# Kernel tuning notes

Measured on AMD Instinct MI355X. Metric: run time of the kernel, lower is better.

## Reference

```python
import math
import jax, jax.numpy as jnp
from jax import lax

D_MODEL = 1024
BATCH = 8
SEQ = 2048
DEPTH = 2
DEC_BATCH = 128
DEC_SEQ = 8

N_MIXERS = 2
N_A = (DEPTH + 1) // 2
N_B = DEPTH // 2
HGRN_HEADS = 8
HGRN_DK = 128
HGRN_DV = D_MODEL // HGRN_HEADS
MLSTM_HEADS = 8
MLSTM_DV = D_MODEL // MLSTM_HEADS
MLSTM_DK = MLSTM_DV // 2
D_FF = 4 * D_MODEL
CHUNK = 64
GATE_SOFTCAP = 15.0
EPS = 1e-6


F32 = jnp.float32


def rmsnorm(x, w):
    x32 = x.astype(F32)
    y = x32 * lax.rsqrt(jnp.mean(x32 * x32, axis=-1, keepdims=True) + EPS)
    return (y * w.astype(F32)).astype(x.dtype)


def head_rmsnorm(o, w):
    H, d = o.shape[-2], o.shape[-1]
    return o * lax.rsqrt(jnp.mean(o * o, axis=-1, keepdims=True) + EPS) * w.astype(F32).reshape(H, d)


def softcap(x, cap):
    return cap * jnp.tanh(x / cap)


def _to_chunks(a, L):
    B, T, H, d = a.shape
    return a.reshape(B, T // L, L, H, d).transpose(1, 0, 3, 2, 4)


def _from_chunks(a):
    NC, B, H, L, d = a.shape
    return a.transpose(1, 0, 3, 2, 4).reshape(B, NC * L, H, d)


def hgrn2_recurrence(q, k, v, log_f, S0):
    T = q.shape[1]
    L = math.gcd(T, CHUNK)
    causal = jnp.tril(jnp.ones((L, L), dtype=bool))

    def step(S, inp):
        qc, kc, vc, fc = inp
        b = jnp.cumsum(fc, axis=2)
        diff = b[:, :, :, None, :] - b[:, :, None, :, :]
        decay = jnp.exp(jnp.where(causal[:, :, None], diff, -jnp.inf))
        A = jnp.einsum('bhtd,bhsd,bhtsd->bhts', qc, kc, decay)
        o = jnp.einsum('bhts,bhsv->bhtv', A, vc) + jnp.einsum('bhtd,bhdv->bhtv', qc * jnp.exp(b), S)
        bL = b[:, :, -1:, :]
        S_new = jnp.exp(bL[:, :, 0, :, None]) * S + jnp.einsum('bhsd,bhsv->bhdv', kc * jnp.exp(bL - b), vc)
        return S_new, o

    S_T, o = lax.scan(step, S0, (_to_chunks(q, L), _to_chunks(k, L), _to_chunks(v, L), _to_chunks(log_f, L)))
    return _from_chunks(o), S_T


def hgrn2_mixer(h, S0, w_in, lb, out_norm_w, w_out):
    B, T, _ = h.shape
    hk = HGRN_HEADS * HGRN_DK
    hv = HGRN_HEADS * HGRN_DV
    proj = h @ w_in
    q, f, i, g = jnp.split(proj, [hk, 2 * hk, 2 * hk + hv], axis=-1)
    forget = lb + (1.0 - lb) * jax.nn.sigmoid(f.astype(F32))
    log_f = jnp.log(forget)
    k = 1.0 - forget
    shp = lambda a, d: a.reshape(B, T, HGRN_HEADS, d)
    o, S_T = hgrn2_recurrence(shp(jax.nn.silu(q.astype(F32)), HGRN_DK), shp(k, HGRN_DK),
                              shp(i.astype(F32), HGRN_DV), shp(log_f, HGRN_DK), S0.astype(F32))
    o = head_rmsnorm(o, out_norm_w) * shp(jax.nn.silu(g.astype(F32)), HGRN_DV)
    out = o.reshape(B, T, hv).astype(h.dtype) @ w_out
    return out, S_T.astype(S0.dtype)


def mlstm_recurrence(q, k, v, log_i, log_f, C0, n0, m0):
    T = q.shape[1]
    L = math.gcd(T, CHUNK)
    causal = jnp.tril(jnp.ones((L, L), dtype=bool))

    def step(carry, inp):
        C, n, m = carry
        qc, kc, vc, ic, fc = inp
        ic = ic[..., 0]
        fc = fc[..., 0]
        b = jnp.cumsum(fc, axis=-1)
        logw = jnp.where(causal, b[..., :, None] - b[..., None, :] + ic[..., None, :], -jnp.inf)
        inter = b + m[..., None]
        m_t = jnp.maximum(inter, jnp.max(logw, axis=-1))
        w_intra = jnp.exp(logw - m_t[..., None])
        w_inter = jnp.exp(inter - m_t)
        s = jnp.einsum('bhtd,bhsd->bhts', qc, kc) * w_intra
        num = jnp.einsum('bhts,bhsv->bhtv', s, vc) + w_inter[..., None] * jnp.einsum('bhtd,bhdv->bhtv', qc, C)
        den = jnp.sum(s, axis=-1) + w_inter * jnp.einsum('bhtd,bhd->bht', qc, n)
        h = num / jnp.maximum(jnp.abs(den), jnp.exp(-m_t))[..., None]
        bL = b[..., -1]
        g = bL[..., None] - b + ic
        m_new = jnp.maximum(bL + m, jnp.max(g, axis=-1))
        ws = jnp.exp(g - m_new[..., None])
        wc = jnp.exp(bL + m - m_new)
        C_new = wc[..., None, None] * C + jnp.einsum('bhs,bhsd,bhsv->bhdv', ws, kc, vc)
        n_new = wc[..., None] * n + jnp.einsum('bhs,bhsd->bhd', ws, kc)
        return (C_new, n_new, m_new), h

    (C_T, n_T, m_T), h = lax.scan(
        step, (C0, n0, m0),
        (_to_chunks(q, L), _to_chunks(k, L), _to_chunks(v, L),
         _to_chunks(log_i[..., None], L), _to_chunks(log_f[..., None], L)))
    return _from_chunks(h), C_T, n_T, m_T


def mlstm_mixer(h, C0, n0, m0, w_in, gate_bias, out_norm_w, w_out):
    B, T, _ = h.shape
    H = MLSTM_HEADS
    qk = H * MLSTM_DK
    hv = H * MLSTM_DV
    proj = (h @ w_in).astype(F32)
    q, k, v, o, gi, gf = jnp.split(proj, [qk, 2 * qk, 2 * qk + hv, 2 * qk + 2 * hv, 2 * qk + 2 * hv + H], axis=-1)
    gb = gate_bias.astype(F32)
    log_i = softcap(gi + gb[:H], GATE_SOFTCAP)
    log_f = jax.nn.log_sigmoid(softcap(gf + gb[H:], GATE_SOFTCAP))
    q = q * (MLSTM_DK ** -0.5)
    hh, C_T, n_T, m_T = mlstm_recurrence(
        q.reshape(B, T, H, MLSTM_DK), k.reshape(B, T, H, MLSTM_DK), v.reshape(B, T, H, MLSTM_DV),
        log_i, log_f, C0.astype(F32), n0.astype(F32), m0.astype(F32))
    hh = head_rmsnorm(hh, out_norm_w) * jax.nn.sigmoid(o).reshape(B, T, H, MLSTM_DV)
    out = hh.reshape(B, T, hv).astype(h.dtype) @ w_out
    return out, C_T.astype(C0.dtype), n_T.astype(n0.dtype), m_T.astype(m0.dtype)


def sqrelu_mlp(x, w_up, w_down):
    return jnp.square(jax.nn.relu(x @ w_up)) @ w_down


def trunk(x, S_in, C_in, n_in, m_in, norm_mixer_w, norm_ffn_w, hgrn_w_in, hgrn_lower_bound_logits,
          hgrn_out_norm_w, hgrn_w_out, mlstm_w_in, mlstm_gate_bias, mlstm_out_norm_w, mlstm_w_out,
          ffn_w_up, ffn_w_down, final_norm_w):
    lower_bounds = jnp.cumsum(jax.nn.softmax(hgrn_lower_bound_logits.astype(F32), axis=0), axis=0)
    S_out, C_out, n_out, m_out = [], [], [], []
    for layer in range(DEPTH):
        hn = rmsnorm(x, norm_mixer_w[layer])
        j = layer // N_MIXERS
        if layer % N_MIXERS == 0:
            out, S = hgrn2_mixer(hn, S_in[j], hgrn_w_in[j], lower_bounds[layer], hgrn_out_norm_w[j], hgrn_w_out[j])
            S_out.append(S)
        else:
            out, C, n, m = mlstm_mixer(hn, C_in[j], n_in[j], m_in[j], mlstm_w_in[j], mlstm_gate_bias[j],
                                       mlstm_out_norm_w[j], mlstm_w_out[j])
            C_out.append(C)
            n_out.append(n)
            m_out.append(m)
        x = x + out
        x = x + sqrelu_mlp(rmsnorm(x, norm_ffn_w[layer]), ffn_w_up[layer], ffn_w_down[layer])
    y = rmsnorm(x, final_norm_w)
    return y, jnp.stack(S_out), jnp.stack(C_out), jnp.stack(n_out), jnp.stack(m_out)


def setup_inputs(seed: int = 0) -> dict:
    key = jax.random.key(seed)
    ks = jax.random.split(key, 24)
    nrm = lambda k, shape, s: jax.random.normal(k, shape, F32) * s
    hk = HGRN_HEADS * HGRN_DK
    hv = HGRN_HEADS * HGRN_DV
    qk = MLSTM_HEADS * MLSTM_DK
    mv = MLSTM_HEADS * MLSTM_DV
    H = MLSTM_HEADS
    gate_bias = jnp.concatenate([
        nrm(ks[10], (N_B, H), 0.1),
        3.0 + 3.0 * jax.random.uniform(ks[11], (N_B, H), F32)], axis=-1)
    return {
        "x_prompt": nrm(ks[0], (BATCH, SEQ, D_MODEL), 1.0),
        "x_sample": nrm(ks[1], (DEC_BATCH, DEC_SEQ, D_MODEL), 1.0),
        "state_hgrn_S": nrm(ks[2], (N_A, DEC_BATCH, HGRN_HEADS, HGRN_DK, HGRN_DV), 0.5),
        "state_mlstm_C": nrm(ks[3], (N_B, DEC_BATCH, MLSTM_HEADS, MLSTM_DK, MLSTM_DV), 0.3),
        "state_mlstm_n": nrm(ks[4], (N_B, DEC_BATCH, MLSTM_HEADS, MLSTM_DK), 0.3),
        "state_mlstm_m": jax.random.uniform(ks[5], (N_B, DEC_BATCH, MLSTM_HEADS), F32, -2.0, 2.0),
        "norm_mixer_w": 1.0 + nrm(ks[6], (DEPTH, D_MODEL), 0.02),
        "norm_ffn_w": 1.0 + nrm(ks[7], (DEPTH, D_MODEL), 0.02),
        "hgrn_w_in": nrm(ks[8], (N_A, D_MODEL, 2 * hk + 2 * hv), D_MODEL ** -0.5),
        "hgrn_lower_bound_logits": nrm(ks[9], (DEPTH + 1, hk), 0.1),
        "hgrn_out_norm_w": 1.0 + nrm(ks[12], (N_A, hv), 0.02),
        "hgrn_w_out": nrm(ks[13], (N_A, hv, D_MODEL), hv ** -0.5),
        "mlstm_w_in": nrm(ks[14], (N_B, D_MODEL, 2 * qk + 2 * mv + 2 * H), D_MODEL ** -0.5),
        "mlstm_gate_bias": gate_bias,
        "mlstm_out_norm_w": 1.0 + nrm(ks[15], (N_B, mv), 0.02),
        "mlstm_w_out": nrm(ks[16], (N_B, mv, D_MODEL), mv ** -0.5),
        "ffn_w_up": nrm(ks[17], (DEPTH, D_MODEL, D_FF), D_MODEL ** -0.5),
        "ffn_w_down": nrm(ks[18], (DEPTH, D_FF, D_MODEL), D_FF ** -0.5),
        "final_norm_w": 1.0 + nrm(ks[19], (D_MODEL,), 0.02),
    }


def reference(x_prompt, x_sample, state_hgrn_S, state_mlstm_C, state_mlstm_n, state_mlstm_m,
              norm_mixer_w, norm_ffn_w, hgrn_w_in, hgrn_lower_bound_logits, hgrn_out_norm_w, hgrn_w_out,
              mlstm_w_in, mlstm_gate_bias, mlstm_out_norm_w, mlstm_w_out, ffn_w_up, ffn_w_down, final_norm_w):
    Bp = x_prompt.shape[0]
    S0 = jnp.zeros((N_A, Bp) + state_hgrn_S.shape[2:], state_hgrn_S.dtype)
    C0 = jnp.zeros((N_B, Bp) + state_mlstm_C.shape[2:], state_mlstm_C.dtype)
    n0 = jnp.zeros((N_B, Bp) + state_mlstm_n.shape[2:], state_mlstm_n.dtype)
    m0 = jnp.zeros((N_B, Bp) + state_mlstm_m.shape[2:], state_mlstm_m.dtype)
    y_prompt, S_p, C_p, n_p, m_p = trunk(
        x_prompt, S0, C0, n0, m0, norm_mixer_w, norm_ffn_w, hgrn_w_in, hgrn_lower_bound_logits,
        hgrn_out_norm_w, hgrn_w_out, mlstm_w_in, mlstm_gate_bias, mlstm_out_norm_w, mlstm_w_out,
        ffn_w_up, ffn_w_down, final_norm_w)
    y_sample, S_s, C_s, n_s, m_s = trunk(
        x_sample, state_hgrn_S, state_mlstm_C, state_mlstm_n, state_mlstm_m, norm_mixer_w, norm_ffn_w,
        hgrn_w_in, hgrn_lower_bound_logits, hgrn_out_norm_w, hgrn_w_out, mlstm_w_in, mlstm_gate_bias,
        mlstm_out_norm_w, mlstm_w_out, ffn_w_up, ffn_w_down, final_norm_w)
    return (y_prompt, y_sample, S_p, C_p, n_p, m_p, S_s, C_s, n_s, m_s)
```

## Files before the change

### kernel.hip

```cpp
#include <hip/hip_runtime.h>
#include <cstdio>
#include <cstdint>
#include <cmath>
namespace pg8 {
#define PG8_LAS __attribute__((address_space(3)))
typedef unsigned short bf16_t;
typedef short bf16x8 __attribute__((ext_vector_type(8)));
typedef float f32x4 __attribute__((ext_vector_type(4)));
typedef unsigned u32x4 __attribute__((ext_vector_type(4)));
constexpr int BM = 256, BK = 64, HALF = 128, HTB = HALF * BK * 2  , STAGE_BYTES = 8 * HTB, NXCD = 8, WGM = 8;

__host__ __device__ __forceinline__ int lds_byte(int r, int c) { const int st = (r >> 4) * 2 + (c >> 5), rr = r & 15, cc = c & 31, ob = rr * 64 + cc * 2; return st * 1024 + (ob ^ (((ob >> 9) & 1) << 5)); }
__host__ __device__ __forceinline__ void stage_rc(int b, int& R, int& C) { const int st = b / 1024, sb = b % 1024, swz = sb ^ (((sb >> 9) & 1) << 5); R = (st >> 1) * 16 + swz / 64; C = (st & 1) * 32 + (swz % 64) / 2; }
__host__ __device__ __forceinline__ int perm32(int rho) { const int n = rho >> 4, i = rho & 15; return 8 * (i >> 2) + 4 * n + (i & 3); }

struct Unit { int pm, pn; };
struct Gemm { const bf16_t* A; const bf16_t* Bt; int M, N, K; };

struct StaticOrder {
    int nM, nN, nwg, G, c;
    __host__ __device__ void init(int M, int N, int G_, int c_) { nM = M / BM; nN = N / BM; nwg = nM * nN; G = G_; c = c_; }
    __host__ __device__ bool next(int i, Unit& u) const {
        const long L = (long)i * G + c; if (L >= nwg) return false;
        int wgid = (int)L; { const int q = nwg / NXCD, r = nwg % NXCD, xcd = wgid % NXCD, off = wgid / NXCD; wgid = (xcd < r ? xcd * (q + 1) : r * (q + 1) + (xcd - r) * q) + off; }
// ... 125 lines not shown
    __device__ __forceinline__ void operator()(const f32x4 (&acc)[2][2][4][2], const Unit& u, int wr, int wc, int fr, int fq) const {
        const int pn = u.pn;
        if (pn < 2) run<0>(acc, u, wr, wc, fr, fq); else if (pn < 4) run<1>(acc, u, wr, wc, fr, fq); else if (pn < 8) run<2>(acc, u, wr, wc, fr, fq); else if (pn < 12) run<3>(acc, u, wr, wc, fr, fq); else gates(acc, u, wr, wc, fr, fq);
    }
    __device__ __forceinline__ void extra(const f32x4 (&accE)[2], const Unit& u, int wr, int wc, int fr, int fq) const {
        const int pn = u.pn, row = XROW0 + 16 * u.pm + fr;
        const float rs = rsqrtf(ss[row] * (1.0f / 1024.0f) + NORM_EPS);
        float x[8];
#pragma unroll
        for (int j = 0; j < 8; ++j) x[j] = accE[j >> 2][j & 3] * rs;
        if (pn == 12) {
            if (wr != 0 || wc != 0 || fq >= 2) return;
#pragma unroll
            for (int j = 0; j < 8; ++j) { const float y2 = (x[j] + gb[8 * fq + j]) * (2.0f / 15.0f); const float z = 15.0f - 30.0f * __builtin_amdgcn_rcpf(__expf(y2) + 1.0f); x[j] = fq == 0 ? z : -__logf(1.0f + __expf(-z)); }
            float* o = GT + (size_t)row * 16 + 8 * fq;
            *(f32x4*)o = (f32x4){x[0], x[1], x[2], x[3]}; *(f32x4*)(o + 4) = (f32x4){x[4], x[5], x[6], x[7]};
            return;
        }
        const int grp = pn < 2 ? 0 : pn < 4 ? 1 : pn < 8 ? 2 : 3, tb = grp == 0 ? 0 : grp == 1 ? 2 : grp == 2 ? 4 : 8, ld = grp < 2 ? 512 : 1024;
        const int gc0 = (pn - tb) * BM + wr * HALF + wc * 32 + 8 * fq;
        bf16_t* dst = grp == 0 ? Qm : grp == 1 ? Km : grp == 2 ? Vm : Om;
        if (grp == 0) {
#pragma unroll
            for (int j = 0; j < 8; ++j) x[j] *= 0.125f;
        }
        if (grp == 3) {
#pragma unroll
            for (int j = 0; j < 8; ++j) x[j] = sigm(x[j]);
        }
        u32x4 w; w.x = pkbf(x[0], x[1]); w.y = pkbf(x[2], x[3]); w.z = pkbf(x[4], x[5]); w.w = pkbf(x[6], x[7]);
        *(u32x4*)(dst + (size_t)row * ld + gc0) = w;
    }
};

struct EpiUp {
    static constexpr bool PERM = true, AFTER_DRAIN = false;
    bf16_t* U; const float* ss;
    __device__ __forceinline__ void operator()(const f32x4 (&acc)[2][2][4][2], const Unit& u, int wr, int wc, int fr, int fq) const {
        const int row0 = u.pm * BM + wr * 64 + fr, c0 = u.pn * BM + wc * 32 + 8 * fq;
#pragma unroll
        for (int ai = 0; ai < 2; ++ai)
#pragma unroll
            for (int m = 0; m < 4; ++m) { const int row = row0 + ai * HALF + m * 16; const float rs = rsqrtf(ss[row] * (1.0f / 1024.0f) + NORM_EPS);
                bf16_t* rowp = U + (size_t)row * 4096 + c0;
#pragma unroll
                for (int bj = 0; bj < 2; ++bj) { float x[8];
#pragma unroll
                    for (int n = 0; n < 2; ++n)
#pragma unroll
                        for (int j = 0; j < 4; ++j) { const float a = fmaxf(acc[ai][bj][m][n][j] * rs, 0.0f); x[4 * n + j] = a * a; }
                    u32x4 w; w.x = pkbf(x[0], x[1]); w.y = pkbf(x[2], x[3]); w.z = pkbf(x[4], x[5]); w.w = pkbf(x[6], x[7]);
                    *(u32x4*)(rowp + bj * HALF) = w; } }
    }
    __device__ __forceinline__ void extra(const f32x4 (&accE)[2], const Unit& u, int wr, int wc, int fr, int fq) const {
        const int row = XROW0 + 16 * u.pm + fr, c0 = u.pn * BM + wr * HALF + wc * 32 + 8 * fq;
        const float rs = rsqrtf(ss[row] * (1.0f / 1024.0f) + NORM_EPS);
        float x[8];
#pragma unroll
        for (int j = 0; j < 8; ++j) { const float a = fmaxf(accE[j >> 2][j & 3] * rs, 0.0f); x[j] = a * a; }
        u32x4 w; w.x = pkbf(x[0], x[1]); w.y = pkbf(x[2], x[3]); w.z = pkbf(x[4], x[5]); w.w = pkbf(x[6], x[7]);
        *(u32x4*)(U + (size_t)row * 4096 + c0) = w;
    }
};

struct EpiDummy {
    static constexpr bool PERM = true, AFTER_DRAIN = false;
    bf16_t* O;
    __device__ __forceinline__ void operator()(const f32x4 (&acc)[2][2][4][2], const Unit& u, int wr, int wc, int fr, int fq) const {
        const int row0 = u.pm * BM + wr * 64 + fr, c0 = u.pn * BM + wc * 32 + 8 * fq;
#pragma unroll
        for (int ai = 0; ai < 2; ++ai)
#pragma unroll
            for (int m = 0; m < 4; ++m) { bf16_t* rowp = O + (size_t)(row0 + ai * HALF + m * 16) * 1024 + c0;
#pragma unroll
                for (int bj = 0; bj < 2; ++bj) { u32x4 w; w.x = pkbf(acc[ai][bj][m][0][0], acc[ai][bj][m][0][1]); w.y = pkbf(acc[ai][bj][m][0][2], acc[ai][bj][m][0][3]); w.z = pkbf(acc[ai][bj][m][1][0], acc[ai][bj][m][1][1]); w.w = pkbf(acc[ai][bj][m][1][2], acc[ai][bj][m][1][3]);
                    *(u32x4*)(rowp + bj * HALF) = w; } }
    }
    __device__ __forceinline__ void extra(const f32x4 (&accE)[2], const Unit& u, int wr, int wc, int fr, int fq) const {
        const int row = XROW0 + 16 * u.pm + fr, c0 = u.pn * BM + wr * HALF + wc * 32 + 8 * fq;
        u32x4 w; w.x = pkbf(accE[0][0], accE[0][1]); w.y = pkbf(accE[0][2], accE[0][3]); w.z = pkbf(accE[1][0], accE[1][1]); w.w = pkbf(accE[1][2], accE[1][3]);
        *(u32x4*)(O + (size_t)row * 1024 + c0) = w;
    }
};
struct EpiResid {
    static constexpr bool PERM = false, AFTER_DRAIN = false;
    const float* base0; const float* base1; float* X; bf16_t* Xb; float* ssq;
    __device__ __forceinline__ void operator()(const f32x4 (&acc)[2][2][4][2], const Unit& u, int wr, int wc, int fr, int fq) const {
        const int row0 = u.pm * BM + wr * 64 + fr, c0 = u.pn * BM + wc * 32 + 4 * fq;
        const float* bs = u.pm < 64 ? base0 : base1 - (size_t)16384 * 1024;
#pragma unroll
        for (int ai = 0; ai < 2; ++ai)
#pragma unroll
            for (int m = 0; m < 4; ++m) { const int row = row0 + ai * HALF + m * 16; const size_t off = (size_t)row * 1024 + c0; float s = 0.f;
#pragma unroll
                for (int bj = 0; bj < 2; ++bj)
#pragma unroll
                    for (int n = 0; n < 2; ++n) { const f32x4 b = *(const f32x4*)(bs + off + bj * HALF + n * 16); const f32x4 v = b + acc[ai][bj][m][n];
                        *(f32x4*)(X + off + bj * HALF + n * 16) = v; u32x2 w; w.x = pkbf(v[0], v[1]); w.y = pkbf(v[2], v[3]); *(u32x2*)(Xb + off + bj * HALF + n * 16) = w;
                        s += (v[0] * v[0] + v[1] * v[1]) + (v[2] * v[2] + v[3] * v[3]); }
                s += __shfl_xor(s, 16); s += __shfl_xor(s, 32);
                if (fq == 0) atomicAdd(ssq + row, s); }
    }
    __device__ __forceinline__ void extra(const f32x4 (&accE)[2], const Unit& u, int wr, int wc, int fr, int fq) const {
        const int row = XROW0 + 16 * u.pm + fr, c0 = u.pn * BM + wr * HALF + wc * 32 + 4 * fq;
        const float* bs = base1 - (size_t)XROW0 * 1024; const size_t off = (size_t)row * 1024 + c0; float s = 0.f;
#pragma unroll
        for (int n = 0; n < 2; ++n) { const f32x4 b = *(const f32x4*)(bs + off + n * 16); const f32x4 v = b + accE[n];
            *(f32x4*)(X + off + n * 16) = v; u32x2 w; w.x = pkbf(v[0], v[1]); w.y = pkbf(v[2], v[3]); *(u32x2*)(Xb + off + n * 16) = w;
            s += (v[0] * v[0] + v[1] * v[1]) + (v[2] * v[2] + v[3] * v[3]); }
        s += __shfl_xor(s, 16); s += __shfl_xor(s, 32);
        if (fq == 0) atomicAdd(ssq + row, s);
    }
};
template <class Epi, class Sched, bool ALIGN_EPI = false, bool SP2 = false>
__device__ __forceinline__ void gemm_phase(PG8_LAS unsigned char* lds, const Gemm g, const Sched& S, const Epi& E) {
    const int tid = threadIdx.x, wid = __builtin_amdgcn_readfirstlane(tid >> 6), lane = tid & 63, wr = wid >> 2, wc = wid & 3, fr = lane & 15, fq = lane >> 4;
    const int K = g.K, nt = K / BK;
    unsigned voffA[2], voffB[2];
#pragma unroll
    for (int i = 0; i < 2; ++i) { int R, C; stage_rc(tid * 16 + i * 8192, R, C); const int Rb = Epi::PERM ? ((R & ~31) + perm32(R & 31)) : R;
        voffA[i] = (unsigned)(R * K + C) * 2u; voffB[i] = (unsigned)(Rb * K + C) * 2u; }
    const size_t kstep = (size_t)(BK * 2);
    const size_t hstep = (size_t)HALF * K * 2;
    const size_t tstep = 2 * hstep;
    const unsigned ldsw = (unsigned)wid * 1024u;
    const int aoff = lds_byte(wr * 64 + fr, fq * 8), boff = lds_byte(wc * 32 + fr, fq * 8);
#define PG8_SA(b, h) (((b) * 2 + (h)) * HTB)
#define PG8_SB(b, h) ((4 + (b) * 2 + (h)) * HTB)
#define PG8_STAGE(bufoff, gbase, voff) do { _Pragma("unroll") for (int _i = 0; _i < 2; ++_i) \
        __builtin_amdgcn_global_load_lds((const unsigned*)((const char*)(gbase) + (voff)[_i]), (PG8_LAS unsigned*)(lds + (bufoff) + ldsw + _i * 8192), 16, 0, 0); } while (0)
#define PG8_LDA(dst, b, h) do { _Pragma("unroll") for (int m = 0; m < 4; ++m) _Pragma("unroll") for (int k = 0; k < 2; ++k) dst[m][k] = *(const PG8_LAS bf16x8*)(lds + PG8_SA(b, h) + aoff + m * 2048 + k * 1024); } while (0)
#define PG8_LDB(dst, b, h) do { _Pragma("unroll") for (int n = 0; n < 2; ++n) _Pragma("unroll") for (int k = 0; k < 2; ++k) dst[n][k] = *(const PG8_LAS bf16x8*)(lds + PG8_SB(b, h) + boff + n * 2048 + k * 1024); } while (0)
#define PG8_MMA(ai, bj, At, Bt) do { __builtin_amdgcn_s_setprio(1); _Pragma("unroll") for (int m = 0; m < 4; ++m) _Pragma("unroll") for (int n = 0; n < 2; ++n) _Pragma("unroll") for (int k = 0; k < 2; ++k) \
        acc[ai][bj][m][n] = __builtin_amdgcn_mfma_f32_16x16x32_bf16(Bt[n][k], At[m][k], acc[ai][bj][m][n], 0, 0, 0); __builtin_amdgcn_s_setprio(0); } while (0)
#define PG8_WAIT_V(n) asm volatile("s_waitcnt vmcnt(" #n ")" ::: "memory")
#define PG8_WAIT_L(n) asm volatile("s_waitcnt lgkmcnt(" #n ")" ::: "memory")
#define PG8_BAR __builtin_amdgcn_s_barrier()
#define PG8_SCHED __builtin_amdgcn_sched_barrier(0)
    Unit cur, nxt; int ui = 0;
    if (!S.next(0, cur)) return;
    f32x4 acc[2][2][4][2];
#pragma unroll
    for (int a = 0; a < 2; ++a)
#pragma unroll
        for (int b = 0; b < 2; ++b)
#pragma unroll
            for (int m = 0; m < 4; ++m)
#pragma unroll
                for (int n = 0; n < 2; ++n) acc[a][b][m][n] = (f32x4){0.f, 0.f, 0.f, 0.f};
    bf16x8 At[4][2], B0[2][2], B1[2][2];
    const char* cA = (const char*)g.A + (size_t)cur.pm * tstep; const char* cB = (const char*)g.Bt + (size_t)cur.pn * tstep;
    S.a_ready(cur);
    if constexpr (SP2) {
        PG8_STAGE(PG8_SB(0, 0), cB, voffB); PG8_STAGE(PG8_SB(0, 1), cB + hstep, voffB); PG8_STAGE(PG8_SA(0, 0), cA, voffA); PG8_STAGE(PG8_SA(0, 1), cA + hstep, voffA);
        if (wr == 1) PG8_BAR;
        PG8_WAIT_V(2); PG8_BAR;
        PG8_STAGE(PG8_SB(1, 0), cB + kstep, voffB); PG8_STAGE(PG8_SA(1, 0), cA + kstep, voffA); PG8_STAGE(PG8_SB(1, 1), cB + hstep + kstep, voffB);
        PG8_WAIT_V(6); PG8_BAR;
    } else {
        PG8_STAGE(PG8_SB(0, 0), cB, voffB); PG8_STAGE(PG8_SA(0, 0), cA, voffA); PG8_STAGE(PG8_SB(0, 1), cB + hstep, voffB); PG8_STAGE(PG8_SA(0, 1), cA + hstep, voffA);
        if (wr == 1) PG8_BAR;
        PG8_WAIT_V(4); PG8_BAR;
        PG8_STAGE(PG8_SB(1, 0), cB + kstep, voffB); PG8_STAGE(PG8_SA(1, 0), cA + kstep, voffA); PG8_STAGE(PG8_SB(1, 1), cB + hstep + kstep, voffB);
        PG8_WAIT_V(6); PG8_BAR;
    }
    for (;;) {
        const bool has_next = S.next(ui + 1, nxt);
        const char* nA = has_next ? (const char*)g.A + (size_t)nxt.pm * tstep : cA; const char* nB = has_next ? (const char*)g.Bt + (size_t)nxt.pn * tstep : cB;
        for (int t = 0; t < nt; t += 2) {
            const bool last = (t == nt - 2);
            const char* a1 = cA + (size_t)(t + 1) * kstep;
            const char* a2 = last ? nA : cA + (size_t)(t + 2) * kstep; const char* b2 = last ? nB : cB + (size_t)(t + 2) * kstep;
            const char* a3 = a2 + kstep; const char* b3 = b2 + kstep;
            if (last && has_next) S.a_ready(nxt);
            if constexpr (SP2) {
            PG8_LDB(B0, 0, 0); PG8_LDB(B1, 0, 1); PG8_SCHED; PG8_LDA(At, 0, 0); PG8_STAGE(PG8_SA(1, 1), a1 + hstep, voffA);
            PG8_WAIT_V(8); PG8_WAIT_L(0); PG8_BAR; PG8_MMA(0, 0, At, B0); PG8_MMA(0, 1, At, B1); PG8_BAR; PG8_SCHED;
            PG8_LDA(At, 0, 1); PG8_STAGE(PG8_SB(0, 0), b2, voffB); PG8_STAGE(PG8_SB(0, 1), b2 + hstep, voffB); PG8_STAGE(PG8_SA(0, 0), a2, voffA);
            PG8_WAIT_V(8); PG8_WAIT_L(0); PG8_BAR; PG8_MMA(1, 0, At, B0); PG8_MMA(1, 1, At, B1); PG8_BAR; PG8_SCHED;
            PG8_LDB(B0, 1, 0); PG8_LDB(B1, 1, 1); PG8_SCHED; PG8_LDA(At, 1, 0); PG8_STAGE(PG8_SA(0, 1), a2 + hstep, voffA);
            PG8_WAIT_V(8); PG8_WAIT_L(0); PG8_BAR; PG8_MMA(0, 0, At, B0); PG8_MMA(0, 1, At, B1); PG8_BAR; PG8_SCHED;
            PG8_LDA(At, 1, 1); PG8_STAGE(PG8_SB(1, 0), b3, voffB); PG8_STAGE(PG8_SB(1, 1), b3 + hstep, voffB); PG8_STAGE(PG8_SA(1, 0), a3, voffA);
            PG8_WAIT_V(8); PG8_WAIT_L(0); PG8_BAR; PG8_MMA(1, 0, At, B0); PG8_MMA(1, 1, At, B1); PG8_BAR; PG8_SCHED;
            } else {
            PG8_LDB(B0, 0, 0); PG8_SCHED; PG8_LDA(At, 0, 0); PG8_STAGE(PG8_SA(1, 1), a1 + hstep, voffA);
            PG8_WAIT_L(8); PG8_BAR; PG8_WAIT_L(0); PG8_MMA(0, 0, At, B0); PG8_BAR; PG8_SCHED;
            PG8_LDB(B1, 0, 1); PG8_STAGE(PG8_SB(0, 0), b2, voffB);
            PG8_BAR; PG8_WAIT_L(0); PG8_MMA(0, 1, At, B1); PG8_BAR;
            PG8_LDA(At, 0, 1); PG8_STAGE(PG8_SA(0, 0), a2, voffA);
            PG8_BAR; PG8_WAIT_L(0); PG8_MMA(1, 0, At, B0); PG8_BAR; PG8_SCHED;
            PG8_STAGE(PG8_SB(0, 1), b2 + hstep, voffB);
            PG8_WAIT_V(6); PG8_BAR; PG8_MMA(1, 1, At, B1); PG8_BAR;
// ... 657 lines not shown
        const f32x4 v0 = *(const f32x4*)(basep + off) + x0, v1 = *(const f32x4*)(basep + off + 4) + x1;
        *(f32x4*)(X + off) = v0; *(f32x4*)(X + off + 4) = v1;
        *(v4u*)(Xb + off) = (v4u){pk2(v0[0], v0[1]), pk2(v0[2], v0[3]), pk2(v1[0], v1[1]), pk2(v1[2], v1[3])};
        float sq = (v0[0] * v0[0] + v0[1] * v0[1]) + (v0[2] * v0[2] + v0[3] * v0[3]) + (v1[0] * v1[0] + v1[1] * v1[1]) + (v1[2] * v1[2] + v1[3] * v1[3]);
        sq += __shfl_xor(sq, 1); sq += __shfl_xor(sq, 2); sq += __shfl_xor(sq, 4);
        if (cg == 0) atomicAdd(ssq + R0 + row, sq); }
}
struct Args { const float* in[19]; float* out; unsigned char* ws; int ph_lo, ph_hi, li, pad; };
#ifndef PG8_SP2
#define PG8_SP2 true
#endif
#ifndef PG8_ALIGN
#define PG8_ALIGN true
#endif
__global__ void __launch_bounds__(NWAVES * 64, 2) trunk_fwd(Args args) {
    extern __shared__ __attribute__((aligned(16))) unsigned char lds_raw[];
    LAS unsigned char* lds = (LAS unsigned char*)lds_raw;
    volatile LAS unsigned* MISC = (volatile LAS unsigned*)(lds + MISC_OFF);
    const int tid = threadIdx.x, lane = tid & 63, wave = __builtin_amdgcn_readfirstlane(tid >> 6);
    const int G = gridDim.x, bx = blockIdx.x;
    unsigned char* ws = args.ws; float* out = args.out;
    gu32* ctl = (gu32*)(ws + WS_CTL);
    float* SS = (float*)(ws + WS_SS); float* LB = (float*)(ws + WS_LB);
    bf16* Win0 = (bf16*)(ws + WS_WIN0); bf16* Wout0 = (bf16*)(ws + WS_WOUT0); bf16* Wup0 = (bf16*)(ws + WS_WUP0); bf16* Wdn0 = (bf16*)(ws + WS_WDN0);
    bf16* Win1 = (bf16*)(ws + WS_WIN1); bf16* Wout1 = (bf16*)(ws + WS_WOUT1); bf16* Wup1 = (bf16*)(ws + WS_WUP1); bf16* Wdn1 = (bf16*)(ws + WS_WDN1);
    bf16* Xb = (bf16*)(ws + WS_XB); bf16* U = (bf16*)(ws + WS_ACT);
    bf16* Qb = (bf16*)(ws + WS_Q); bf16* LFb = (bf16*)(ws + WS_LF); bf16* Vb = (bf16*)(ws + WS_V); bf16* Gb = (bf16*)(ws + WS_G);
    bf16* Qm = (bf16*)(ws + WS_QM); bf16* Km = (bf16*)(ws + WS_KM); bf16* Vm = (bf16*)(ws + WS_VM); bf16* Om = (bf16*)(ws + WS_OM); float* GTg = (float*)(ws + WS_GT);
    float* X = out + OUT_Y;
    for (int u = tid; u < (LDS_BYTES - LDSCTL_OFF) / 4; u += NWAVES * 64) ((LAS unsigned*)(lds + LDSCTL_OFF))[u] = 0u;
    __syncthreads();
    XcdBarrier bar; bar.bar = (unsigned*)(ctl + CW_BAR); bar.x = 0; bar.st = nullptr;
    if (MK_N_LAUNCHES == 1) bar = xcd_barrier_post((unsigned*)(ctl + CW_BAR), MISC + 8);
    const int lo = args.ph_lo, hi = args.ph_hi;
#define IN(k) (lo <= (k) && (k) < hi)
#define SEAM(k) do { if (IN(k) && IN((k) + 1)) xcd_barrier(bar); } while (0)

    if (IN(0)) {
        LAS float* scr = (LAS float*)(lds + wave * 16384);
        const int gw = bx * NWAVES + wave, NGW = G * NWAVES;
        constexpr int I0 = 16 * 128, I1 = 16 * 32, I2 = 16 * 128, I3 = 64 * 32, I4 = 16 * 97, I5 = I1, I6 = I2, I7 = I3, NITEMS = I0 + I1 + I2 + I3 + I4 + I5 + I6 + I7;
        for (int it = gw; it < NITEMS; it += NGW) {
            int r = it;
            if (r < I0) { p0_transpose_item(args.in[8], 1024, 4096, args.in[6], Win0, scr, r, lane); continue; } r -= I0;
            if (r < I1) { p0_transpose_item(args.in[11], 1024, 1024, nullptr, Wout0, scr, r, lane); continue; } r -= I1;
            if (r < I2) { p0_transpose_item(args.in[16], 1024, 4096, args.in[7], Wup0, scr, r, lane); continue; } r -= I2;
            if (r < I3) { p0_transpose_item(args.in[17], 4096, 1024, nullptr, Wdn0, scr, r, lane); continue; } r -= I3;
            if (r < I4) { p0_transpose_item(args.in[12], 1024, NIN1, args.in[6] + 1024, Win1, scr, r, lane); continue; } r -= I4;
            if (r < I5) { p0_transpose_item(args.in[15], 1024, 1024, nullptr, Wout1, scr, r, lane); continue; } r -= I5;
            if (r < I6) { p0_transpose_item(args.in[16] + (size_t)1024 * 4096, 1024, 4096, args.in[7] + 1024, Wup1, scr, r, lane); continue; } r -= I6;
            p0_transpose_item(args.in[17] + (size_t)4096 * 1024, 4096, 1024, nullptr, Wdn1, scr, r, lane);
        }
        for (int m = gw; m < MROWS; m += NGW) {
            const float* xr = m < MP ? args.in[0] + (size_t)m * 1024 : args.in[1] + (size_t)(m - MP) * 1024;
            f32x4 v[4]; float s = 0.f;
#pragma unroll
            for (int j = 0; j < 4; ++j) { v[j] = *((const f32x4*)xr + lane + 64 * j); s += (v[j][0] * v[j][0] + v[j][1] * v[j][1]) + (v[j][2] * v[j][2] + v[j][3] * v[j][3]); }
            s = wave_sum(s); if (lane == 0) SS[m] = s;
#pragma unroll
            for (int j = 0; j < 4; ++j) *((v2u*)(Xb + (size_t)m * 1024) + lane + 64 * j) = (v2u){pk2(v[j][0], v[j][1]), pk2(v[j][2], v[j][3])};
        }
        if (bx == 0) for (int d = tid; d < 1024; d += NWAVES * 64) { const float l0 = args.in[9][d], l1 = args.in[9][1024 + d], l2 = args.in[9][2048 + d]; const float mx = fmaxf(l0, fmaxf(l1, l2));
            const float e0 = expf(l0 - mx), e1 = expf(l1 - mx), e2 = expf(l2 - mx); LB[d] = e0 / (e0 + e1 + e2); }
    }
    SEAM(0);
    if (IN(1)) { pg8::Gemm g{Xb, Win0, MP, 4096, 1024}; pg8::StaticOrder S; S.init(MP, 4096, G, bx);
        pg8::EpiHgrnIn E{Qb, LFb, Vb, Gb, SS, LB};
        pg8::gemm_phase_x<pg8::EpiHgrnIn, pg8::StaticOrder>(lds, g, MP, S, E); }
    SEAM(1);
    if (IN(2)) {
        float* Escr = (float*)(ws + WS_XB); float* Dscr = (float*)(ws + WS_XB + 16 * MiB);
        for (int it = bx; it < 192; it += G) hgrn_seg_item<true>(lds, (it / 3) >> 3, (it / 3) & 7, it % 3, Qb, LFb, Vb, Gb, Qb, args.in[10], Escr, Dscr, out + OUT_SP);
        for (int it = bx; it < 768; it += G) hgrn_sample_item(lds, it >> 3, it & 7, Qb, LFb, Vb, Gb, Qb, args.in[10], args.in[2], out + OUT_SS);
        if (G == 256) { if (bx >= 192) for (int it = 768 + (bx - 192) * 4; it < 772 + (bx - 192) * 4; ++it) hgrn_sample_item(lds, it >> 3, it & 7, Qb, LFb, Vb, Gb, Qb, args.in[10], args.in[2], out + OUT_SS); }
        else for (int it = 768 + bx; it < 1024; it += G) hgrn_sample_item(lds, it >> 3, it & 7, Qb, LFb, Vb, Gb, Qb, args.in[10], args.in[2], out + OUT_SS);
    }
    SEAM(2);
    if (IN(3)) {
        float* Escr = (float*)(ws + WS_XB); float* Dscr = (float*)(ws + WS_XB + 16 * MiB);
        for (int it = bx; it < 256; it += G) hgrn_seg_item<false>(lds, it >> 5, (it >> 2) & 7, it & 3, Qb, LFb, Vb, Gb, Qb, args.in[10], Escr, Dscr, out + OUT_SP);
    }
    SEAM(3);
    if (IN(4)) { pg8::Gemm g{Qb, Wout0, MP, 1024, 1024}; pg8::StaticOrder S; S.init(MP, 1024, G, bx);
        pg8::EpiResid E{args.in[0], args.in[1], X, Xb, SS + MROWS};
        pg8::gemm_phase_x<pg8::EpiResid, pg8::StaticOrder>(lds, g, MP, S, E); }
    SEAM(4);
    if (IN(5)) { pg8::Gemm g{Xb, Wup0, MP, 4096, 1024}; pg8::StaticOrder S; S.init(MP, 4096, G, bx);
        pg8::EpiUp E{U, SS + MROWS};
        pg8::gemm_phase_x<pg8::EpiUp, pg8::StaticOrder>(lds, g, MP, S, E); }
    SEAM(5);
    if (IN(6)) { pg8::Gemm g{U, Wdn0, MP, 1024, 4096}; pg8::StaticOrder S; S.init(MP, 1024, G, bx);
        pg8::EpiResid E{X, X + (size_t)MP * 1024, X, Xb, SS + 2 * MROWS};
        pg8::gemm_phase_x<pg8::EpiResid, pg8::StaticOrder>(lds, g, MP, S, E); }
    SEAM(6);
    if (IN(7)) { pg8::Gemm g{Xb, Win1, MP, NIN1P, 1024}; pg8::StaticOrder S; S.init(MP, NIN1P, G, bx);
        pg8::EpiMlstmIn E{Qm, Km, Vm, Om, GTg, SS + 2 * MROWS, args.in[13]};
        pg8::gemm_phase_x<pg8::EpiMlstmIn, pg8::StaticOrder>(lds, g, MP, S, E); }
    SEAM(7);
    if (IN(8)) {
        float* Escr = (float*)(ws + WS_XB); float* Mscr = (float*)(ws + WS_XB + 16 * MiB);
        for (int it = bx; it < 192; it += G) mlstm_seg_item<true>(lds, (it / 3) >> 3, (it / 3) & 7, it % 3, Qm, Km, Vm, Om, GTg, Vm, args.in[14], Escr, Mscr, out + OUT_CP, out + OUT_NP, out + OUT_MP);
        for (int it = bx; it < 768; it += G) mlstm_sample_item(lds, it >> 3, it & 7, Qm, Km, Vm, Om, GTg, Vm, args.in[14], args.in[3], args.in[4], args.in[5], out + OUT_CS, out + OUT_NS, out + OUT_MS);
        if (G == 256) { if (bx >= 192) for (int it = 768 + (bx - 192) * 4; it < 772 + (bx - 192) * 4; ++it) mlstm_sample_item(lds, it >> 3, it & 7, Qm, Km, Vm, Om, GTg, Vm, args.in[14], args.in[3], args.in[4], args.in[5], out + OUT_CS, out + OUT_NS, out + OUT_MS); }
        else for (int it = 768 + bx; it < 1024; it += G) mlstm_sample_item(lds, it >> 3, it & 7, Qm, Km, Vm, Om, GTg, Vm, args.in[14], args.in[3], args.in[4], args.in[5], out + OUT_CS, out + OUT_NS, out + OUT_MS);
    }
    SEAM(8);
    if (IN(9)) {
        float* Escr = (float*)(ws + WS_XB); float* Mscr = (float*)(ws + WS_XB + 16 * MiB);
        for (int it = bx; it < 256; it += G) mlstm_seg_item<false>(lds, it >> 5, (it >> 2) & 7, it & 3, Qm, Km, Vm, Om, GTg, Vm, args.in[14], Escr, Mscr, out + OUT_CP, out + OUT_NP, out + OUT_MP);
    }
    SEAM(9);
    if (IN(10)) { pg8::Gemm g{Vm, Wout1, MP, 1024, 1024}; pg8::StaticOrder S; S.init(MP, 1024, G, bx);
        pg8::EpiResid E{X, X + (size_t)MP * 1024, X, Xb, SS + 3 * MROWS};
        pg8::gemm_phase_x<pg8::EpiResid, pg8::StaticOrder>(lds, g, MP, S, E); }
    SEAM(10);
    if (IN(11)) { pg8::Gemm g{Xb, Wup1, MP, 4096, 1024}; pg8::StaticOrder S; S.init(MP, 4096, G, bx);
        pg8::EpiUp E{U, SS + 3 * MROWS};
        pg8::gemm_phase_x<pg8::EpiUp, pg8::StaticOrder>(lds, g, MP, S, E); }
    SEAM(11);
    if (IN(12)) { pg8::Gemm g{U, Wdn1, MP, 1024, 4096}; pg8::StaticOrder S; S.init(MP, 1024, G, bx);
        pg8::EpiResid E{X, X + (size_t)MP * 1024, X, Xb, SS + 4 * MROWS};
        pg8::gemm_phase_x<pg8::EpiResid, pg8::StaticOrder>(lds, g, MP, S, E); }
    SEAM(12);
    if (IN(13)) {
        const int gw = bx * NWAVES + wave, NGW = G * NWAVES; const float* wf = args.in[18];
        f32x4 wv[4];
#pragma unroll
        for (int j = 0; j < 4; ++j) wv[j] = *((const f32x4*)wf + lane + 64 * j);
        for (int m = gw; m < MROWS; m += NGW) { const float rs = rsqrtf(SS[4 * MROWS + m] * (1.0f / 1024.0f) + 1e-6f); f32x4* xr = (f32x4*)(X + (size_t)m * 1024);
#pragma unroll
            for (int j = 0; j < 4; ++j) xr[lane + 64 * j] = xr[lane + 64 * j] * rs * wv[j]; }
    }
#undef IN
#undef SEAM
}

extern "C" void kernel_launch(void* const* d_in, const int* in_sizes, int n_in, void* d_out, int out_size, void* d_ws, size_t ws_size, hipStream_t stream) {
    static int grid = 0;
    if (grid == 0) {
        if (n_in != 19 || out_size != (int)OUT_END || ws_size < WS_END) { fprintf(stderr, "kernel_launch: unexpected shapes: n_in %d out %d ws %zu\n", n_in, out_size, ws_size); grid = -1; return; }
        int dev = 0, cus = 0, per_cu = 0;
        if (hipGetDevice(&dev) != hipSuccess || hipDeviceGetAttribute(&cus, hipDeviceAttributeMultiprocessorCount, dev) != hipSuccess) { grid = -1; return; }
        if (hipFuncSetAttribute((const void*)trunk_fwd, hipFuncAttributeMaxDynamicSharedMemorySize, LDS_BYTES) != hipSuccess) { fprintf(stderr, "kernel_launch: hipFuncSetAttribute failed\n"); grid = -1; return; }
        if (hipOccupancyMaxActiveBlocksPerMultiprocessor(&per_cu, (const void*)trunk_fwd, NWAVES * 64, LDS_BYTES) != hipSuccess || per_cu < 1) { fprintf(stderr, "kernel_launch: occupancy query says %d blocks per CU\n", per_cu); grid = -1; return; }
        (void)hipGetLastError();
        grid = cus;
    }
    if (grid < 0) return;
    (void)hipMemsetAsync((char*)d_ws + WS_CTL, 0, CTL_ZERO_BYTES, stream);
    Args a{};
    for (int i = 0; i < 19; ++i) a.in[i] = (const float*)d_in[i];
    a.out = (float*)d_out; a.ws = (unsigned char*)d_ws;
#if MK_N_LAUNCHES == 1
    a.ph_lo = 0; a.ph_hi = N_PHASES; a.li = 0;
    hipLaunchKernelGGL(trunk_fwd, dim3(grid), dim3(NWAVES * 64), LDS_BYTES, stream, a);
#else
    for (int li = 0; li < N_PHASES; ++li) { a.ph_lo = li; a.ph_hi = li + 1; a.li = li; hipLaunchKernelGGL(trunk_fwd, dim3(grid), dim3(NWAVES * 64), LDS_BYTES, stream, a); }
#endif
}
```

Measured before the change: 1.320 ms.

## Keep residual stream in bf16 only, dropping the fp32 residual copy

The residual epilogue no longer writes an fp32 copy of the hidden state. It reads the previous residual back from the bf16 buffer, except in the first residual step, which still reads the fp32 inputs. The epilogue switches to a permuted column layout so each lane handles 8 contiguous columns with 16-byte bf16 loads and stores. The final norm reads the bf16 residual, and the mLSTM scratch is moved to a different workspace region. This removes fp32 residual reads and writes in every residual GEMM epilogue, but accumulating the residual in bf16 loses precision against the fp32 reference.

```diff
diff --git a/kernel.hip b/kernel.hip
--- a/kernel.hip
+++ b/kernel.hip
@@ -231,32 +231,36 @@
         *(u32x4*)(O + (size_t)row * 1024 + c0) = w;
     }
 };
-struct EpiResid {
-    static constexpr bool PERM = false, AFTER_DRAIN = false;
-    const float* base0; const float* base1; float* X; bf16_t* Xb; float* ssq;
+template <bool BASE_F32> struct EpiResid {
+    static constexpr bool PERM = true, AFTER_DRAIN = false;
+    const float* base0; const float* base1; bf16_t* Xb; float* ssq;
+    __device__ __forceinline__ void row8(const float* brow, size_t off, const f32x4& a0, const f32x4& a1, float& s) const {
+        float v[8];
+        if (BASE_F32) { const f32x4 b0 = *(const f32x4*)(brow + off), b1 = *(const f32x4*)(brow + off + 4);
+#pragma unroll
+            for (int j = 0; j < 4; ++j) { v[j] = b0[j] + a0[j]; v[4 + j] = b1[j] + a1[j]; } }
+        else { const u32x4 b = *(const u32x4*)(Xb + off);
+#pragma unroll
+            for (int j = 0; j < 4; ++j) { v[j] = __builtin_bit_cast(float, (j & 1) ? (b[j >> 1] & 0xffff0000u) : (b[j >> 1] << 16)) + a0[j]; v[4 + j] = __builtin_bit_cast(float, (j & 1) ? (b[2 + (j >> 1)] & 0xffff0000u) : (b[2 + (j >> 1)] << 16)) + a1[j]; } }
+        u32x4 w; w.x = pkbf(v[0], v[1]); w.y = pkbf(v[2], v[3]); w.z = pkbf(v[4], v[5]); w.w = pkbf(v[6], v[7]);
+        *(u32x4*)(Xb + off) = w;
+#pragma unroll
+        for (int j = 0; j < 8; ++j) s += v[j] * v[j];
+    }
     __device__ __forceinline__ void operator()(const f32x4 (&acc)[2][2][4][2], const Unit& u, int wr, int wc, int fr, int fq) const {
-        const int row0 = u.pm * BM + wr * 64 + fr, c0 = u.pn * BM + wc * 32 + 4 * fq;
-        const float* bs = u.pm < 64 ? base0 : base1 - (size_t)16384 * 1024;
+        const int row0 = u.pm * BM + wr * 64 + fr, c0 = u.pn * BM + wc * 32 + 8 * fq;
 #pragma unroll
         for (int ai = 0; ai < 2; ++ai)
 #pragma unroll
             for (int m = 0; m < 4; ++m) { const int row = row0 + ai * HALF + m * 16; const size_t off = (size_t)row * 1024 + c0; float s = 0.f;
 #pragma unroll
-                for (int bj = 0; bj < 2; ++bj)
-#pragma unroll
-                    for (int n = 0; n < 2; ++n) { const f32x4 b = *(const f32x4*)(bs + off + bj * HALF + n * 16); const f32x4 v = b + acc[ai][bj][m][n];
-                        *(f32x4*)(X + off + bj * HALF + n * 16) = v; u32x2 w; w.x = pkbf(v[0], v[1]); w.y = pkbf(v[2], v[3]); *(u32x2*)(Xb + off + bj * HALF + n * 16) = w;
-                        s += (v[0] * v[0] + v[1] * v[1]) + (v[2] * v[2] + v[3] * v[3]); }
+                for (int bj = 0; bj < 2; ++bj) row8(base0, off + bj * HALF, acc[ai][bj][m][0], acc[ai][bj][m][1], s);
                 s += __shfl_xor(s, 16); s += __shfl_xor(s, 32);
                 if (fq == 0) atomicAdd(ssq + row, s); }
     }
     __device__ __forceinline__ void extra(const f32x4 (&accE)[2], const Unit& u, int wr, int wc, int fr, int fq) const {
-        const int row = XROW0 + 16 * u.pm + fr, c0 = u.pn * BM + wr * HALF + wc * 32 + 4 * fq;
-        const float* bs = base1 - (size_t)XROW0 * 1024; const size_t off = (size_t)row * 1024 + c0; float s = 0.f;
-#pragma unroll
-        for (int n = 0; n < 2; ++n) { const f32x4 b = *(const f32x4*)(bs + off + n * 16); const f32x4 v = b + accE[n];
-            *(f32x4*)(X + off + n * 16) = v; u32x2 w; w.x = pkbf(v[0], v[1]); w.y = pkbf(v[2], v[3]); *(u32x2*)(Xb + off + n * 16) = w;
-            s += (v[0] * v[0] + v[1] * v[1]) + (v[2] * v[2] + v[3] * v[3]); }
+        const int row = XROW0 + 16 * u.pm + fr, c0 = u.pn * BM + wr * HALF + wc * 32 + 8 * fq;
+        float s = 0.f; row8(base1 - (size_t)XROW0 * 1024, (size_t)row * 1024 + c0, accE[0], accE[1], s);
         s += __shfl_xor(s, 16); s += __shfl_xor(s, 32);
         if (fq == 0) atomicAdd(ssq + row, s);
     }
@@ -1080,23 +1084,23 @@
     }
     SEAM(3);
     if (IN(4)) { pg8::Gemm g{Qb, Wout0, MP, 1024, 1024}; pg8::StaticOrder S; S.init(MP, 1024, G, bx);
-        pg8::EpiResid E{args.in[0], args.in[1], X, Xb, SS + MROWS};
-        pg8::gemm_phase_x<pg8::EpiResid, pg8::StaticOrder>(lds, g, MP, S, E); }
+        pg8::EpiResid<true> E{args.in[0], args.in[1], Xb, SS + MROWS};
+        pg8::gemm_phase_x<pg8::EpiResid<true>, pg8::StaticOrder>(lds, g, MP, S, E); }
     SEAM(4);
     if (IN(5)) { pg8::Gemm g{Xb, Wup0, MP, 4096, 1024}; pg8::StaticOrder S; S.init(MP, 4096, G, bx);
         pg8::EpiUp E{U, SS + MROWS};
         pg8::gemm_phase_x<pg8::EpiUp, pg8::StaticOrder>(lds, g, MP, S, E); }
     SEAM(5);
     if (IN(6)) { pg8::Gemm g{U, Wdn0, MP, 1024, 4096}; pg8::StaticOrder S; S.init(MP, 1024, G, bx);
-        pg8::EpiResid E{X, X + (size_t)MP * 1024, X, Xb, SS + 2 * MROWS};
-        pg8::gemm_phase_x<pg8::EpiResid, pg8::StaticOrder>(lds, g, MP, S, E); }
+        pg8::EpiResid<false> E{nullptr, nullptr, Xb, SS + 2 * MROWS};
+        pg8::gemm_phase_x<pg8::EpiResid<false>, pg8::StaticOrder>(lds, g, MP, S, E); }
     SEAM(6);
     if (IN(7)) { pg8::Gemm g{Xb, Win1, MP, NIN1P, 1024}; pg8::StaticOrder S; S.init(MP, NIN1P, G, bx);
         pg8::EpiMlstmIn E{Qm, Km, Vm, Om, GTg, SS + 2 * MROWS, args.in[13]};
         pg8::gemm_phase_x<pg8::EpiMlstmIn, pg8::StaticOrder>(lds, g, MP, S, E); }
     SEAM(7);
     if (IN(8)) {
-        float* Escr = (float*)(ws + WS_XB); float* Mscr = (float*)(ws + WS_XB + 16 * MiB);
+        float* Escr = (float*)(ws + WS_GT + 2 * MiB); float* Mscr = (float*)(ws + WS_GT + 14 * MiB);
         for (int it = bx; it < 192; it += G) mlstm_seg_item<true>(lds, (it / 3) >> 3, (it / 3) & 7, it % 3, Qm, Km, Vm, Om, GTg, Vm, args.in[14], Escr, Mscr, out + OUT_CP, out + OUT_NP, out + OUT_MP);
         for (int it = bx; it < 768; it += G) mlstm_sample_item(lds, it >> 3, it & 7, Qm, Km, Vm, Om, GTg, Vm, args.in[14], args.in[3], args.in[4], args.in[5], out + OUT_CS, out + OUT_NS, out + OUT_MS);
         if (G == 256) { if (bx >= 192) for (int it = 768 + (bx - 192) * 4; it < 772 + (bx - 192) * 4; ++it) mlstm_sample_item(lds, it >> 3, it & 7, Qm, Km, Vm, Om, GTg, Vm, args.in[14], args.in[3], args.in[4], args.in[5], out + OUT_CS, out + OUT_NS, out + OUT_MS); }
@@ -1104,30 +1108,30 @@
     }
     SEAM(8);
     if (IN(9)) {
-        float* Escr = (float*)(ws + WS_XB); float* Mscr = (float*)(ws + WS_XB + 16 * MiB);
+        float* Escr = (float*)(ws + WS_GT + 2 * MiB); float* Mscr = (float*)(ws + WS_GT + 14 * MiB);
         for (int it = bx; it < 256; it += G) mlstm_seg_item<false>(lds, it >> 5, (it >> 2) & 7, it & 3, Qm, Km, Vm, Om, GTg, Vm, args.in[14], Escr, Mscr, out + OUT_CP, out + OUT_NP, out + OUT_MP);
     }
     SEAM(9);
     if (IN(10)) { pg8::Gemm g{Vm, Wout1, MP, 1024, 1024}; pg8::StaticOrder S; S.init(MP, 1024, G, bx);
-        pg8::EpiResid E{X, X + (size_t)MP * 1024, X, Xb, SS + 3 * MROWS};
-        pg8::gemm_phase_x<pg8::EpiResid, pg8::StaticOrder>(lds, g, MP, S, E); }
+        pg8::EpiResid<false> E{nullptr, nullptr, Xb, SS + 3 * MROWS};
+        pg8::gemm_phase_x<pg8::EpiResid<false>, pg8::StaticOrder>(lds, g, MP, S, E); }
     SEAM(10);
     if (IN(11)) { pg8::Gemm g{Xb, Wup1, MP, 4096, 1024}; pg8::StaticOrder S; S.init(MP, 4096, G, bx);
         pg8::EpiUp E{U, SS + 3 * MROWS};
         pg8::gemm_phase_x<pg8::EpiUp, pg8::StaticOrder>(lds, g, MP, S, E); }
     SEAM(11);
     if (IN(12)) { pg8::Gemm g{U, Wdn1, MP, 1024, 4096}; pg8::StaticOrder S; S.init(MP, 1024, G, bx);
-        pg8::EpiResid E{X, X + (size_t)MP * 1024, X, Xb, SS + 4 * MROWS};
-        pg8::gemm_phase_x<pg8::EpiResid, pg8::StaticOrder>(lds, g, MP, S, E); }
+        pg8::EpiResid<false> E{nullptr, nullptr, Xb, SS + 4 * MROWS};
+        pg8::gemm_phase_x<pg8::EpiResid<false>, pg8::StaticOrder>(lds, g, MP, S, E); }
     SEAM(12);
     if (IN(13)) {
         const int gw = bx * NWAVES + wave, NGW = G * NWAVES; const float* wf = args.in[18];
         f32x4 wv[4];
 #pragma unroll
         for (int j = 0; j < 4; ++j) wv[j] = *((const f32x4*)wf + lane + 64 * j);
-        for (int m = gw; m < MROWS; m += NGW) { const float rs = rsqrtf(SS[4 * MROWS + m] * (1.0f / 1024.0f) + 1e-6f); f32x4* xr = (f32x4*)(X + (size_t)m * 1024);
-#pragma unroll
-            for (int j = 0; j < 4; ++j) xr[lane + 64 * j] = xr[lane + 64 * j] * rs * wv[j]; }
+        for (int m = gw; m < MROWS; m += NGW) { const float rs = rsqrtf(SS[4 * MROWS + m] * (1.0f / 1024.0f) + 1e-6f); f32x4* yr = (f32x4*)(X + (size_t)m * 1024); const v2u* xr = (const v2u*)(Xb + (size_t)m * 1024);
+#pragma unroll
+            for (int j = 0; j < 4; ++j) { const v2u x = xr[lane + 64 * j]; yr[lane + 64 * j] = (f32x4){bflo(x.x), bfhi(x.x), bflo(x.y), bfhi(x.y)} * rs * wv[j]; } }
     }
 #undef IN
 #undef SEAM
```

After: 1.202 ms. 8.9% less time.
